# Optimization experiments

Hardware: AMD Instinct MI355X
Metric: run time of the kernel (lower is better)

Reference implementation:

```python
"""Hybrid decoder trunk: DEPTH=2 post-norm (DeepNorm) layers.
Layer 0 (even): one combined input projection feeds two parallel head groups,
  A = stick-breaking attention (8 heads x 128) and
  B = multi-scale causal pooling mixer (4 channel groups x 256, windows 2/4/8/16).
  Each group is multiplied by its own SiLU gate path, then the groups are
  concatenated and passed through one output projection.
Layer 1 (odd): C = RWKV-7 time mixing (32 heads x 64) with a SiLU gate path.
Every layer: x <- LayerNorm(alpha * x + sublayer(x)), alpha = (2*DEPTH)^(1/4).
Input x: (BATCH, SEQ, D_MODEL) float32. Output: (BATCH, SEQ, D_MODEL).
"""
import jax, jax.numpy as jnp
from jax import lax

D_MODEL = 2048
BATCH = 4
SEQ = 4096
DEPTH = 2

SB_HEADS = 8
SB_HEAD_DIM = 128
SB_WIDTH = SB_HEADS * SB_HEAD_DIM
POOL_WINDOWS = (2, 4, 8, 16)
POOL_GROUPS = len(POOL_WINDOWS)
POOL_WIDTH = D_MODEL - SB_WIDTH
POOL_GROUP_DIM = POOL_WIDTH // POOL_GROUPS
MIX_WIDTH = SB_WIDTH + POOL_WIDTH
EVEN_IN = 4 * SB_WIDTH + 2 * POOL_WIDTH
BLOCK_Q = 128

RWKV_HEAD_DIM = 64
RWKV_HEADS = D_MODEL // RWKV_HEAD_DIM
DECAY_LORA = 96
ICLR_LORA = 96
GN_EPS = 64e-5
L2_EPS = 1e-12

LN_EPS = 1e-5
DEEPNORM_ALPHA = (2 * DEPTH) ** 0.25
DEEPNORM_BETA = (8 * DEPTH) ** -0.25
N_EVEN = (DEPTH + 1) // 2
N_ODD = DEPTH // 2


def layer_norm(x, g, b):
    xf = x.astype(jnp.float32)
    mean = jnp.mean(xf, axis=-1, keepdims=True)
    var = jnp.mean(jnp.square(xf - mean), axis=-1, keepdims=True)
    return ((xf - mean) * lax.rsqrt(var + LN_EPS) * g + b).astype(x.dtype)


def stick_breaking_attention(q, k, v):
    S = q.shape[2]
    scale = SB_HEAD_DIM ** -0.5
    outs = []
    for start in range(0, S, BLOCK_Q):
        end = start + BLOCK_Q
        qb = q[:, :, start:end].astype(jnp.float32)
        kb = k[:, :, :end].astype(jnp.float32)
        vb = v[:, :, :end]
        z = jnp.einsum('bhqd,bhkd->bhqk', qb, kb) * scale
        t_idx = start + jnp.arange(BLOCK_Q)[:, None]
        s_idx = jnp.arange(end)[None, :]
        causal = s_idx < t_idx
        log_keep = jnp.where(causal, jax.nn.log_sigmoid(-z), 0.0)
        later = lax.cumsum(log_keep, axis=3, reverse=True) - log_keep
        weights = jnp.where(causal, jnp.exp(jax.nn.log_sigmoid(z) + later), 0.0)
        outs.append(jnp.einsum('bhqk,bhkd->bhqd', weights.astype(vb.dtype), vb))
    return jnp.concatenate(outs, axis=2)


def multiscale_pool(u, w_pool, pool_scale):
    B_, S, _ = u.shape
    ug = u.reshape(B_, S, POOL_GROUPS, POOL_GROUP_DIM).astype(jnp.float32)
    c0 = jnp.concatenate([jnp.zeros_like(ug[:, :1]), jnp.cumsum(ug, axis=1)], axis=1)
    pos = jnp.arange(1, S + 1, dtype=jnp.float32)
    outs = []
    for g, w in enumerate(POOL_WINDOWS):
        cg = c0[:, :, g]
        lower = jnp.concatenate([jnp.zeros_like(cg[:, :w - 1]), cg[:, :S - w + 1]], axis=1)
        count = jnp.minimum(pos, float(w))[None, :, None]
        outs.append((cg[:, 1:] - lower) / count - ug[:, :, g])
    pooled = jnp.stack(outs, axis=2)
    mixed = jnp.einsum('bsgc,gcd->bsgd', pooled, w_pool.astype(jnp.float32))
    return (mixed.reshape(B_, S, POOL_WIDTH) * pool_scale).astype(u.dtype)


def even_layer(x, w_in, w_pool, pool_scale, w_out):
    B_, S, _ = x.shape
    h = x @ w_in
    q, k, v, g_a, u, g_b = jnp.split(
        h, [SB_WIDTH, 2 * SB_WIDTH, 3 * SB_WIDTH, 4 * SB_WIDTH, 4 * SB_WIDTH + POOL_WIDTH], axis=-1)

    def heads(t):
        return t.reshape(B_, S, SB_HEADS, SB_HEAD_DIM).transpose(0, 2, 1, 3)

    o_a = stick_breaking_attention(heads(q), heads(k), heads(v))
    o_a = o_a.transpose(0, 2, 1, 3).reshape(B_, S, SB_WIDTH)
    o_b = multiscale_pool(u, w_pool, pool_scale)
    mixed = jnp.concatenate([o_a * jax.nn.silu(g_a), o_b * jax.nn.silu(g_b)], axis=-1)
    return mixed @ w_out


def wkv7_scan(r, w, k, v, kk, a):
    B_, S, H, N = r.shape

    def step(state, inp):
        r_t, w_t, k_t, v_t, kk_t, a_t = inp
        sa = jnp.einsum('bhvk,bhk->bhv', state, -kk_t)
        state = (state * w_t[:, :, None, :]
                 + sa[..., None] * (kk_t * a_t)[:, :, None, :]
                 + v_t[..., None] * k_t[:, :, None, :])
        return state, jnp.einsum('bhvk,bhk->bhv', state, r_t)

    xs = (jnp.moveaxis(r, 1, 0), jnp.moveaxis(w, 1, 0), jnp.moveaxis(k, 1, 0),
          jnp.moveaxis(v, 1, 0), jnp.moveaxis(kk, 1, 0), jnp.moveaxis(a, 1, 0))
    state0 = jnp.zeros((B_, H, N, N), jnp.float32)
    _, out = lax.scan(step, state0, xs)
    return jnp.moveaxis(out, 0, 1)


def odd_layer(x, mu, w_r, w_k, w_v, w_g, w0, w1, w2, a0, a1, a2, k_k, k_a, r_k, gn_w, gn_b, w_o):
    B_, S, D = x.shape
    H, N = RWKV_HEADS, RWKV_HEAD_DIM
    f32 = jnp.float32
    x_prev = jnp.pad(x, ((0, 0), (1, 0), (0, 0)))[:, :S]
    xx = x_prev - x
    xr = x + xx * mu[0]
    xw = x + xx * mu[1]
    xk = x + xx * mu[2]
    xv = x + xx * mu[3]
    xa = x + xx * mu[4]
    xg = x + xx * mu[5]
    r = (xr @ w_r).astype(f32)
    k = (xk @ w_k).astype(f32)
    v = (xv @ w_v).astype(f32)
    g = (xg @ w_g).astype(f32)
    w_log = -jax.nn.softplus(-(w0 + jnp.tanh(xw @ w1) @ w2).astype(f32)) - 0.5
    decay = jnp.exp(-jnp.exp(w_log))
    a = jax.nn.sigmoid((a0 + (xa @ a1) @ a2).astype(f32))
    kk = (k * k_k).reshape(B_, S, H, N)
    kk = kk / jnp.maximum(jnp.sqrt(jnp.sum(kk * kk, axis=-1, keepdims=True)), L2_EPS)
    k = k * (1.0 + (a - 1.0) * k_a)
    r = r.reshape(B_, S, H, N)
    k = k.reshape(B_, S, H, N)
    v = v.reshape(B_, S, H, N)
    o = wkv7_scan(r, decay.reshape(B_, S, H, N), k, v, kk, a.reshape(B_, S, H, N))
    mean = jnp.mean(o, axis=-1, keepdims=True)
    var = jnp.mean(jnp.square(o - mean), axis=-1, keepdims=True)
    o = ((o - mean) * lax.rsqrt(var + GN_EPS)).reshape(B_, S, D) * gn_w + gn_b
    bonus = jnp.sum(r * k * r_k, axis=-1, keepdims=True) * v
    o = (o + bonus.reshape(B_, S, D)) * jax.nn.silu(g)
    return o.astype(x.dtype) @ w_o


def setup_inputs(seed: int = 0) -> dict:
    key = jax.random.key(seed)
    ks = list(jax.random.split(key, 32))
    f32 = jnp.float32

    def nrm(i, shape, scale):
        return scale * jax.random.normal(ks[i], shape, f32)

    def unif(i, shape, lo, hi):
        return jax.random.uniform(ks[i], shape, f32, lo, hi)

    D = D_MODEL
    H, N = RWKV_HEADS, RWKV_HEAD_DIM
    return {
        'x': nrm(0, (BATCH, SEQ, D), 1.0),
        'ev_w_in': nrm(1, (N_EVEN, D, EVEN_IN), D ** -0.5),
        'ev_w_pool': nrm(2, (N_EVEN, POOL_GROUPS, POOL_GROUP_DIM, POOL_GROUP_DIM), POOL_GROUP_DIM ** -0.5),
        'ev_pool_scale': 1.0 + nrm(3, (N_EVEN, POOL_WIDTH), 0.1),
        'ev_w_out': nrm(4, (N_EVEN, MIX_WIDTH, D), DEEPNORM_BETA * MIX_WIDTH ** -0.5),
        'od_mu': unif(5, (N_ODD, 6, D), 0.0, 1.0),
        'od_w_r': nrm(6, (N_ODD, D, D), D ** -0.5),
        'od_w_k': nrm(7, (N_ODD, D, D), D ** -0.5),
        'od_w_v': nrm(8, (N_ODD, D, D), D ** -0.5),
        'od_w_g': nrm(9, (N_ODD, D, D), D ** -0.5),
        'od_w0': unif(10, (N_ODD, D), -6.0, 1.0),
        'od_w1': nrm(11, (N_ODD, D, DECAY_LORA), D ** -0.5),
        'od_w2': nrm(12, (N_ODD, DECAY_LORA, D), 0.5 * DECAY_LORA ** -0.5),
        'od_a0': nrm(13, (N_ODD, D), 0.1),
        'od_a1': nrm(14, (N_ODD, D, ICLR_LORA), D ** -0.5),
        'od_a2': nrm(15, (N_ODD, ICLR_LORA, D), 0.5 * ICLR_LORA ** -0.5),
        'od_k_k': 0.85 + nrm(16, (N_ODD, D), 0.05),
        'od_k_a': 1.0 + nrm(17, (N_ODD, D), 0.05),
        'od_r_k': nrm(18, (N_ODD, H, N), 0.1),
        'od_gn_w': 1.0 + nrm(19, (N_ODD, D), 0.05),
        'od_gn_b': nrm(20, (N_ODD, D), 0.02),
        'od_w_o': nrm(21, (N_ODD, D, D), DEEPNORM_BETA * D ** -0.5),
        'ln_g': 1.0 + nrm(22, (DEPTH, D), 0.02),
        'ln_b': nrm(23, (DEPTH, D), 0.02),
    }


def reference(x, ev_w_in, ev_w_pool, ev_pool_scale, ev_w_out,
              od_mu, od_w_r, od_w_k, od_w_v, od_w_g, od_w0, od_w1, od_w2,
              od_a0, od_a1, od_a2, od_k_k, od_k_a, od_r_k, od_gn_w, od_gn_b, od_w_o,
              ln_g, ln_b):
    for layer in range(DEPTH):
        j = layer // 2
        if layer % 2 == 0:
            y = even_layer(x, ev_w_in[j], ev_w_pool[j], ev_pool_scale[j], ev_w_out[j])
        else:
            y = odd_layer(x, od_mu[j], od_w_r[j], od_w_k[j], od_w_v[j], od_w_g[j],
                          od_w0[j], od_w1[j], od_w2[j], od_a0[j], od_a1[j], od_a2[j],
                          od_k_k[j], od_k_a[j], od_r_k[j], od_gn_w[j], od_gn_b[j], od_w_o[j])
        x = layer_norm(DEEPNORM_ALPHA * x + y, ln_g[layer], ln_b[layer])
    return x
```

## Files before the change

### kernel.hip

```cpp
#include <hip/hip_runtime.h>
#include <hip/hip_bf16.h>
#include <cstdio>
#include <cstdint>

#ifndef MK_N_LAUNCHES
#define MK_N_LAUNCHES 1
#endif

namespace pg8 {
#define PG8_LAS __attribute__((address_space(3)))
typedef unsigned short bf16_t;
typedef short bf16x8 __attribute__((ext_vector_type(8)));
typedef float f32x4 __attribute__((ext_vector_type(4)));
typedef float f32x2 __attribute__((ext_vector_type(2)));
typedef unsigned u32x4 __attribute__((ext_vector_type(4)));
constexpr int BM = 256, BK = 64, HALF = 128, HTB = HALF * BK * 2, STAGE_BYTES = 8 * HTB, NXCD = 8, WGM = 8;

__host__ __device__ __forceinline__ int lds_byte(int r, int c) { const int st = (r >> 4) * 2 + (c >> 5), rr = r & 15, cc = c & 31, ob = rr * 64 + cc * 2; return st * 1024 + (ob ^ (((ob >> 9) & 1) << 5)); }
__host__ __device__ __forceinline__ void stage_rc(int b, int& R, int& C) { const int st = b / 1024, sb = b % 1024, swz = sb ^ (((sb >> 9) & 1) << 5); R = (st >> 1) * 16 + swz / 64; C = (st & 1) * 32 + (swz % 64) / 2; }
__host__ __device__ __forceinline__ int perm32(int rho) { const int n = rho >> 4, i = rho & 15; return 8 * (i >> 2) + 4 * n + (i & 3); }

struct Unit { int pm, pn; };
struct Gemm { const bf16_t* A; const bf16_t* Bt; int M, N, K, lda, ldb; int asel; size_t astride; };
__device__ __forceinline__ const bf16_t* a_base(const Gemm& g, const Unit& u) {
// ... 81 lines not shown
                    v1[0] *= bf_lo(gb.z); v1[1] *= bf_hi(gb.z); v1[2] *= bf_lo(gb.w); v1[3] *= bf_hi(gb.w);
                    u32x4 w; w.x = cvt_pk_bf16(v0[0], v0[1]); w.y = cvt_pk_bf16(v0[2], v0[3]); w.z = cvt_pk_bf16(v1[0], v1[1]); w.w = cvt_pk_bf16(v1[2], v1[3]);
                    *(u32x4*)(MIX + row * 2048 + 1024 + col0 + bj * HALF) = w; }
                asm volatile("" ::: "memory"); }
    }
};
struct EpiY {
    static constexpr bool PERM = true;
    bf16_t* O;
    __device__ __forceinline__ void operator()(const f32x4 (&acc)[2][2][4][2], const Unit& u, int wr, int wc, int fr, int fq) const {
        const int row0 = u.pm * BM + wr * 64 + fr, col0 = u.pn * BM + wc * 32 + 8 * fq;
#pragma unroll
        for (int ai = 0; ai < 2; ++ai)
#pragma unroll
            for (int m = 0; m < 4; ++m) { bf16_t* rowp = O + (size_t)(row0 + ai * HALF + m * 16) * 2048 + col0;
#pragma unroll
                for (int bj = 0; bj < 2; ++bj) { const f32x4 v0 = acc[ai][bj][m][0], v1 = acc[ai][bj][m][1];
                    u32x4 w; w.x = cvt_pk_bf16(v0[0], v0[1]); w.y = cvt_pk_bf16(v0[2], v0[3]); w.z = cvt_pk_bf16(v1[0], v1[1]); w.w = cvt_pk_bf16(v1[2], v1[3]);
                    *(u32x4*)(rowp + bj * HALF) = w; } }
    }
};
struct Epi5 {
    static constexpr bool PERM = true;
    bf16_t* O4[4]; bf16_t* TL; unsigned* cnt; unsigned tgt;
    __device__ __forceinline__ bool wants_publish(const Unit& u) const { return u.pn >= 32; }
    __device__ __forceinline__ void publish(const Unit&) const { __builtin_amdgcn_fence(__ATOMIC_RELEASE, "agent"); __hip_atomic_fetch_add(cnt + 4, 1u, __ATOMIC_RELAXED, __HIP_MEMORY_SCOPE_AGENT); }
    __device__ __forceinline__ void before(const Unit& u, int tid) const {
        if (u.pn >= 32) return;
        const int a = u.pn >> 3;
        if (tid == 0) { __hip_atomic_fetch_add(cnt + a, 1u, __ATOMIC_RELAXED, __HIP_MEMORY_SCOPE_AGENT);
            if (a >= 1) { unsigned sp = 0; while (__hip_atomic_load(cnt + a - 1, __ATOMIC_RELAXED, __HIP_MEMORY_SCOPE_AGENT) < tgt) { __builtin_amdgcn_s_sleep(4); if (++sp > (1u << 22)) break; } } }
        if (a >= 1) __builtin_amdgcn_s_barrier();
    }
    __device__ __forceinline__ void operator()(const f32x4 (&acc)[2][2][4][2], const Unit& u, int wr, int wc, int fr, int fq) const {
        const int row0 = u.pm * BM + wr * 64 + fr, ct = wc * 32 + 8 * fq;
#pragma unroll
        for (int ai = 0; ai < 2; ++ai)
#pragma unroll
            for (int m = 0; m < 4; ++m) { const size_t row = (size_t)(row0 + ai * HALF + m * 16);
#pragma unroll
                for (int bj = 0; bj < 2; ++bj) { f32x4 v0 = acc[ai][bj][m][0], v1 = acc[ai][bj][m][1]; const int c = ct + bj * HALF;
                    bf16_t* dst;
                    if (u.pn < 32) { const int arr = u.pn >> 3; dst = (arr == 0 ? O4[0] : arr == 1 ? O4[1] : arr == 2 ? O4[2] : O4[3]) + row * 2048 + (u.pn & 7) * BM + c;
                        if (arr == 3) {
#pragma unroll
                            for (int e = 0; e < 4; ++e) { v0[e] = siluf_(v0[e]); v1[e] = siluf_(v1[e]); } } }
                    else if (u.pn == 32) { if (c >= 128) continue; dst = TL + row * 256 + c;
#pragma unroll
                        for (int e = 0; e < 4; ++e) { v0[e] = tanhf_(v0[e]); v1[e] = tanhf_(v1[e]); } }
                    else { if (c >= 128) continue; dst = TL + row * 256 + 128 + c; }
                    u32x4 w; w.x = cvt_pk_bf16(v0[0], v0[1]); w.y = cvt_pk_bf16(v0[2], v0[3]); w.z = cvt_pk_bf16(v1[0], v1[1]); w.w = cvt_pk_bf16(v1[2], v1[3]);
                    *(u32x4*)dst = w; } }
    }
};
// ... 2 lines not shown
struct Epi6 {
    static constexpr bool PERM = true;
    unsigned short* LOGW; unsigned short* AA; const float* w0; const float* a0;
    __device__ __forceinline__ void operator()(const f32x4 (&acc)[2][2][4][2], const Unit& u, int wr, int wc, int fr, int fq) const {
        const int row0 = u.pm * BM + wr * 64 + fr; const bool isw = u.pn < 8;
        const int col0 = (u.pn & 7) * BM + wc * 32 + 8 * fq; unsigned short* O = isw ? LOGW : AA; const float* bias = isw ? w0 : a0; const float sc = isw ? -0.6065306597126334f : 1.0f;
#pragma unroll
        for (int bj = 0; bj < 2; ++bj) { const f32x4 b0 = *(const f32x4*)(bias + col0 + bj * HALF), b1 = *(const f32x4*)(bias + col0 + bj * HALF + 4);
#pragma unroll
            for (int ai = 0; ai < 2; ++ai)
#pragma unroll
                for (int m = 0; m < 4; ++m) { f32x4 v0 = acc[ai][bj][m][0] + b0, v1 = acc[ai][bj][m][1] + b1;
#pragma unroll
                    for (int e = 0; e < 4; ++e) { v0[e] = sc * sigmoidf_(v0[e]); v1[e] = sc * sigmoidf_(v1[e]); }
                    u32x4 w; w.x = pk_h2(v0[0], v0[1]); w.y = pk_h2(v0[2], v0[3]); w.z = pk_h2(v1[0], v1[1]); w.w = pk_h2(v1[2], v1[3]);
                    *(u32x4*)(O + (size_t)(row0 + ai * HALF + m * 16) * 2048 + col0 + bj * HALF) = w; } }
    }
};
template <class Epi, class Sched, bool ALIGN_EPI = true, bool PRE = false, bool PUB = false>
__device__ __forceinline__ void gemm_phase(PG8_LAS unsigned char* lds, const Gemm g, const Sched& S, const Epi& E) {
    int tid = threadIdx.x; asm volatile("" : "+v"(tid));
    const int wid = __builtin_amdgcn_readfirstlane(tid >> 6), lane = tid & 63, wr = wid >> 2, wc = wid & 3, fr = lane & 15, fq = lane >> 4;
    const int K = g.K, nt = K / BK;
    unsigned voffA[2], voffB[2];
#pragma unroll
    for (int i = 0; i < 2; ++i) { int R, C; stage_rc(tid * 16 + i * 8192, R, C); const int Rb = Epi::PERM ? ((R & ~31) + perm32(R & 31)) : R;
        voffA[i] = (unsigned)(R * g.lda + C) * 2u; voffB[i] = (unsigned)(Rb * g.ldb + C) * 2u; }
    const size_t kstep = (size_t)(BK * 2);
    const size_t hstepA = (size_t)HALF * g.lda * 2, hstepB = (size_t)HALF * g.ldb * 2;
    const size_t tstepA = 2 * hstepA, tstepB = 2 * hstepB;
    const unsigned ldsw = (unsigned)wid * 1024u;
    const int aoff = lds_byte(wr * 64 + fr, fq * 8), boff = lds_byte(wc * 32 + fr, fq * 8);
#define PG8_SA(b, h) (((b) * 2 + (h)) * HTB)
#define PG8_SB(b, h) ((4 + (b) * 2 + (h)) * HTB)
#define PG8_STAGE(bufoff, gbase, voff) do { _Pragma("unroll") for (int _i = 0; _i < 2; ++_i) \
        __builtin_amdgcn_global_load_lds((const unsigned*)((const char*)(gbase) + (voff)[_i]), (PG8_LAS unsigned*)(lds + (bufoff) + ldsw + _i * 8192), 16, 0, 0); } while (0)
#define PG8_LDA(dst, b, h) do { _Pragma("unroll") for (int m = 0; m < 4; ++m) _Pragma("unroll") for (int k = 0; k < 2; ++k) dst[m][k] = *(const PG8_LAS bf16x8*)(lds + PG8_SA(b, h) + aoff + m * 2048 + k * 1024); } while (0)
#define PG8_LDB(dst, b, h) do { _Pragma("unroll") for (int n = 0; n < 2; ++n) _Pragma("unroll") for (int k = 0; k < 2; ++k) dst[n][k] = *(const PG8_LAS bf16x8*)(lds + PG8_SB(b, h) + boff + n * 2048 + k * 1024); } while (0)
#define PG8_MMA(ai, bj, At, Bt) do { __builtin_amdgcn_s_setprio(1); _Pragma("unroll") for (int m = 0; m < 4; ++m) _Pragma("unroll") for (int n = 0; n < 2; ++n) _Pragma("unroll") for (int k = 0; k < 2; ++k) \
        acc[ai][bj][m][n] = __builtin_amdgcn_mfma_f32_16x16x32_bf16(Bt[n][k], At[m][k], acc[ai][bj][m][n], 0, 0, 0); __builtin_amdgcn_s_setprio(0); } while (0)
#define PG8_WAIT_V(n) asm volatile("s_waitcnt vmcnt(" #n ")" ::: "memory")
#define PG8_WAIT_L(n) asm volatile("s_waitcnt lgkmcnt(" #n ")" ::: "memory")
#define PG8_BAR __builtin_amdgcn_s_barrier()
#define PG8_SCHED __builtin_amdgcn_sched_barrier(0)
    Unit cur, nxt; int ui = 0;
    if (!S.next(0, cur)) return;
    f32x4 acc[2][2][4][2];
#pragma unroll
    for (int a = 0; a < 2; ++a)
#pragma unroll
        for (int b = 0; b < 2; ++b)
#pragma unroll
            for (int m = 0; m < 4; ++m)
#pragma unroll
                for (int n = 0; n < 2; ++n) acc[a][b][m][n] = (f32x4){0.f, 0.f, 0.f, 0.f};
    bf16x8 At[4][2], B0[2][2], B1[2][2];
    const char* cA = (const char*)a_base(g, cur) + (size_t)cur.pm * tstepA; const char* cB = (const char*)g.Bt + (size_t)cur.pn * tstepB;
    PG8_STAGE(PG8_SB(0, 0), cB, voffB); PG8_STAGE(PG8_SB(0, 1), cB + hstepB, voffB); PG8_STAGE(PG8_SA(0, 0), cA, voffA); PG8_STAGE(PG8_SA(0, 1), cA + hstepA, voffA);
    if (wr == 1) PG8_BAR;
    PG8_WAIT_V(2); PG8_BAR;
    PG8_STAGE(PG8_SB(1, 0), cB + kstep, voffB); PG8_STAGE(PG8_SA(1, 0), cA + kstep, voffA); PG8_STAGE(PG8_SB(1, 1), cB + hstepB + kstep, voffB);
    PG8_WAIT_V(6); PG8_BAR;
    for (;;) {
        const bool has_next = S.next(ui + 1, nxt);
        const char* nA = has_next ? (const char*)a_base(g, nxt) + (size_t)nxt.pm * tstepA : cA; const char* nB = has_next ? (const char*)g.Bt + (size_t)nxt.pn * tstepB : cB;
        for (int t = 0; t < nt; t += 2) {
            const bool last = (t == nt - 2);
            const char* a1 = cA + (size_t)(t + 1) * kstep;
            const char* a2 = last ? nA : cA + (size_t)(t + 2) * kstep; const char* b2 = last ? nB : cB + (size_t)(t + 2) * kstep;
            const char* a3 = a2 + kstep; const char* b3 = b2 + kstep;
            PG8_LDB(B0, 0, 0); PG8_LDB(B1, 0, 1); PG8_SCHED; PG8_LDA(At, 0, 0); PG8_STAGE(PG8_SA(1, 1), a1 + hstepA, voffA);
            PG8_WAIT_V(8); PG8_WAIT_L(0); PG8_BAR; PG8_MMA(0, 0, At, B0); PG8_MMA(0, 1, At, B1); PG8_BAR; PG8_SCHED;
            PG8_LDA(At, 0, 1); PG8_STAGE(PG8_SB(0, 0), b2, voffB); PG8_STAGE(PG8_SB(0, 1), b2 + hstepB, voffB); PG8_STAGE(PG8_SA(0, 0), a2, voffA);
            PG8_WAIT_V(8); PG8_WAIT_L(0); PG8_BAR; PG8_MMA(1, 0, At, B0); PG8_MMA(1, 1, At, B1); PG8_BAR; PG8_SCHED;
            PG8_LDB(B0, 1, 0); PG8_LDB(B1, 1, 1); PG8_SCHED; PG8_LDA(At, 1, 0); PG8_STAGE(PG8_SA(0, 1), a2 + hstepA, voffA);
            PG8_WAIT_V(8); PG8_WAIT_L(0); PG8_BAR; PG8_MMA(0, 0, At, B0); PG8_MMA(0, 1, At, B1); PG8_BAR; PG8_SCHED;
            PG8_LDA(At, 1, 1); PG8_STAGE(PG8_SB(1, 0), b3, voffB); PG8_STAGE(PG8_SB(1, 1), b3 + hstepB, voffB); PG8_STAGE(PG8_SA(1, 0), a3, voffA);
            PG8_WAIT_V(8); PG8_WAIT_L(0); PG8_BAR; PG8_MMA(1, 0, At, B0); PG8_MMA(1, 1, At, B1); PG8_BAR; PG8_SCHED;
        }
        if constexpr (ALIGN_EPI) { if (wr == 0) PG8_BAR; }
        if constexpr (PRE) E.before(cur, tid);
        { int l2 = lane; asm volatile("" : "+v"(l2)); E(acc, cur, wr, wc, l2 & 15, l2 >> 4); }
        if constexpr (PUB) { if (E.wants_publish(cur)) {
            PG8_WAIT_V(0); PG8_BAR; PG8_BAR; if (wid == 0 && lane == 0) E.publish(cur); } }
        if (!has_next) break;
#pragma unroll
        for (int a = 0; a < 2; ++a)
#pragma unroll
            for (int b = 0; b < 2; ++b)
#pragma unroll
                for (int m = 0; m < 4; ++m)
#pragma unroll
                    for (int n = 0; n < 2; ++n) acc[a][b][m][n] = (f32x4){0.f, 0.f, 0.f, 0.f};
        cur = nxt; cA = nA; cB = nB; ++ui;
        if constexpr (ALIGN_EPI) { if (wr == 1) PG8_BAR; }
    }
    PG8_WAIT_V(0);
    if constexpr (!ALIGN_EPI) { if (wr == 0) PG8_BAR; }
    PG8_BAR;
#undef PG8_SA
#undef PG8_SB
#undef PG8_STAGE
#undef PG8_LDA
#undef PG8_LDB
#undef PG8_MMA
#undef PG8_WAIT_V
#undef PG8_WAIT_L
#undef PG8_BAR
#undef PG8_SCHED
}
}

namespace sba {
using bf16 = __hip_bfloat16;
typedef short bf16x8 __attribute__((ext_vector_type(8)));
typedef short s16x4 __attribute__((ext_vector_type(4)));
typedef float f32x16 __attribute__((ext_vector_type(16)));
typedef float f32x4 __attribute__((ext_vector_type(4)));
typedef unsigned u32x4 __attribute__((ext_vector_type(4)));
constexpr int NW = 8, QBLK = 32, KVBLK = 64, QB = NW * QBLK, D = 128;
constexpr int PIN = 6144, POUT = 2048;
constexpr int SHM_V = KVBLK * D * 2, SHM_K = KVBLK * D * 2;
// ... 161 lines not shown
#undef STEP
}
#undef ROW
#undef VMW
#undef SLOAD_H
#undef SWRITE_H
#undef KSWZ
#undef SBAR
}

constexpr int NWAVES = 8;
constexpr int N_LAUNCHES = MK_N_LAUNCHES;
constexpr int N_PHASES = 12;
constexpr int BATCH = 4, SEQ = 4096, DM = 2048, M = BATCH * SEQ, MH = M / 2;
constexpr int EVEN_IN = 6144;
constexpr float LN_EPS = 1e-5f, GN_EPS = 64e-5f;
constexpr float ALPHA = 1.4142135623730951f;
constexpr int N2CAT = 4 * DM + 512;

constexpr size_t MiB = 1u << 20;
constexpr size_t WS_CTL = 0, CTL_ZERO_BYTES = 1 * MiB;
constexpr size_t WS_W2CAT = 1 * MiB, WS_WOT = 35 * MiB, WS_L2T = 43 * MiB, WS_STATS = 45 * MiB, WS_D = 46 * MiB;
constexpr size_t WS_WINT = WS_D, WS_WOUTT = WS_D + 24 * MiB, WS_WPOOLT = WS_D + 32 * MiB, WS_XB = WS_D + 33 * MiB, WS_MIX = WS_XB, WS_H = WS_D + 97 * MiB, WS_POOLED = WS_D + 289 * MiB;
constexpr size_t WS_XMIX = WS_D, WS_K2 = WS_D, WS_V2 = WS_D + 64 * MiB, WS_SG = WS_D + 128 * MiB, WS_OG = WS_D + 192 * MiB, WS_AA = WS_D + 256 * MiB, WS_LOGW = WS_D + 320 * MiB;
constexpr size_t WS_R = WS_D + 384 * MiB, WS_TL = WS_D + 448 * MiB, WS_END = WS_D + 456 * MiB;
constexpr size_t WS_Y0 = WS_R;
constexpr size_t WS_GRING = WS_W2CAT;
constexpr size_t WS_Y1 = WS_LOGW;
static_assert(WS_POOLED + 32 * MiB <= WS_END && WS_END <= 512 * MiB, "d_ws map");
constexpr int CW_TMO = 0, CW_CODE = 1, CW_BAR = 4096, CW_ACNT = 8192, CW_GFL = 16384;

constexpr int RING_OFF = 0, RING_BYTES = 159744;
constexpr int LDSCTL_OFF = RING_BYTES, MISC_OFF = LDSCTL_OFF + 320;
constexpr int LDS_BYTES = 163840;

#define GAS __attribute__((address_space(1)))
#define LAS __attribute__((address_space(3)))
typedef unsigned short bf16;
typedef unsigned v4u __attribute__((ext_vector_type(4)));
typedef unsigned v2u __attribute__((ext_vector_type(2)));
typedef float f32x4 __attribute__((ext_vector_type(4)));
typedef float f32x2v __attribute__((ext_vector_type(2)));
typedef GAS unsigned gu32;
#define RLX_AGENT __ATOMIC_RELAXED, __HIP_MEMORY_SCOPE_AGENT
#define LDS_WAIT() asm volatile("s_waitcnt lgkmcnt(0)" ::: "memory")
#define VM_WAIT() asm volatile("s_waitcnt vmcnt(0)" ::: "memory")
__device__ __forceinline__ unsigned f2bf(float f) { unsigned u = __builtin_bit_cast(unsigned, f); return (u + 0x7fffu + ((u >> 16) & 1u)) >> 16; }
__device__ __forceinline__ unsigned pk2(float lo, float hi) { return pg8::cvt_pk_bf16(lo, hi); }
// ... 57 lines not shown
            __builtin_amdgcn_fence(__ATOMIC_ACQUIRE, "agent");
            asm volatile("s_waitcnt vmcnt(0)" ::: "memory");
        }
    }
    __syncthreads();
}

struct Frame {
    LAS unsigned char* lds;
    volatile LAS unsigned* MISC;
    gu32* ctl;
    int vcu, G;
};
#define PHASE_TID() int tid_ = threadIdx.x; asm volatile("" : "+v"(tid_)); const int tid = tid_, lane = tid & 63, wave = __builtin_amdgcn_readfirstlane(tid >> 6); (void)lane; (void)wave
__device__ __forceinline__ float wave_sum(float v) {
#pragma unroll
    for (int o = 1; o < 64; o <<= 1) v += __shfl_xor(v, o);
    return v;
}
__device__ __forceinline__ void p0_transpose_item(const float* W, int N, bf16* WT, int ldwt, int row_off, LAS float* scr, int item, int lane) {
    const int nblk = N / 32, kb = item / nblk, nb = item % nblk, k0 = 64 * kb, n0 = 32 * nb;
    { const int kk8 = lane >> 3, c4 = lane & 7; f32x4 t[8];
#pragma unroll
      for (int i = 0; i < 8; ++i) t[i] = *(const GAS f32x4*)(W + (size_t)(k0 + 8 * i + kk8) * N + n0 + 4 * c4);
#pragma unroll
      for (int i = 0; i < 8; ++i) { LAS float* d = scr + (8 * i + kk8) * 33 + 4 * c4; d[0] = t[i].x; d[1] = t[i].y; d[2] = t[i].z; d[3] = t[i].w; } }
    LDS_WAIT(); asm volatile("" ::: "memory");
    const int c = lane & 7;
#pragma unroll
    for (int j = 0; j < 4; ++j) { const int n = (lane >> 3) + 8 * j; const LAS float* s = scr + (8 * c) * 33 + n;
        v4u o; o.x = pk2(s[0 * 33], s[1 * 33]); o.y = pk2(s[2 * 33], s[3 * 33]); o.z = pk2(s[4 * 33], s[5 * 33]); o.w = pk2(s[6 * 33], s[7 * 33]);
        *(GAS v4u*)(WT + (size_t)(row_off + n0 + n) * ldwt + k0 + 8 * c) = o; }
    LDS_WAIT(); asm volatile("" ::: "memory");
}

struct Args { const float* in[24]; float* out; unsigned char* ws; int ph_lo, ph_hi, li, pad; };

__device__ __forceinline__ void p0_prologue(Frame& F, const Args& a) {
    PHASE_TID();
    unsigned char* ws = a.ws;
    LAS float* scr = (LAS float*)(F.lds + RING_OFF + wave * 16384);
    const int gw = F.vcu * NWAVES + wave, NGW = F.G * NWAVES;
    bf16* WINT = (bf16*)(ws + WS_WINT); bf16* WPOOLT = (bf16*)(ws + WS_WPOOLT);
    constexpr int I_IN = (DM / 64) * (EVEN_IN / 32), I_POOL = (256 / 64) * (256 / 32);
    constexpr int NITEMS = I_IN + 4 * I_POOL;
    for (int it = gw; it < NITEMS; it += NGW) {
        int r = it;
        if (r < I_IN) { p0_transpose_item(a.in[1], EVEN_IN, WINT, DM, 0, scr, r, lane); continue; } r -= I_IN;
        { const int g = r / I_POOL; p0_transpose_item(a.in[2] + (size_t)g * 65536, 256, WPOOLT + (size_t)g * 65536, 256, 0, scr, r % I_POOL, lane); }
    }
    const int gt = F.vcu * (NWAVES * 64) + tid, NGT = F.G * NWAVES * 64;
    { const float* x = a.in[0]; bf16* XB = (bf16*)(ws + WS_XB);
      for (size_t i = (size_t)gt * 2; i < (size_t)M * DM / 8; i += (size_t)2 * NGT) {
          const f32x4 u0 = *(const GAS f32x4*)(x + i * 8), u1 = *(const GAS f32x4*)(x + i * 8 + 4), u2 = *(const GAS f32x4*)(x + i * 8 + 8), u3 = *(const GAS f32x4*)(x + i * 8 + 12);
          *(GAS v4u*)(XB + i * 8) = (v4u){pk2(u0.x, u0.y), pk2(u0.z, u0.w), pk2(u1.x, u1.y), pk2(u1.z, u1.w)};
          *(GAS v4u*)(XB + i * 8 + 8) = (v4u){pk2(u2.x, u2.y), pk2(u2.z, u2.w), pk2(u3.x, u3.y), pk2(u3.z, u3.w)}; } }
}
__device__ __forceinline__ void late_weights(Frame& F, const Args& a) {
    PHASE_TID();
    unsigned char* ws = a.ws;
    LAS float* scr = (LAS float*)(F.lds + RING_OFF + wave * 16384);
    const int gw = F.vcu * NWAVES + wave, NGW = F.G * NWAVES;
    bf16* WOUTT = (bf16*)(ws + WS_WOUTT); bf16* W2CAT = (bf16*)(ws + WS_W2CAT);
    constexpr int I_SQ = (DM / 64) * (DM / 32), I_LORA = (DM / 64) * (96 / 32);
    constexpr int NITEMS = 5 * I_SQ + 2 * I_LORA;
    for (int it = gw; it < NITEMS; it += NGW) {
        int r = it;
        if (r < I_SQ) { p0_transpose_item(a.in[4], DM, WOUTT, DM, 0, scr, r, lane); continue; } r -= I_SQ;
        if (r < 4 * I_SQ) { const int w = r / I_SQ; p0_transpose_item(a.in[6 + w], DM, W2CAT, DM, w * DM, scr, r % I_SQ, lane); continue; } r -= 4 * I_SQ;
        if (r < I_LORA) { p0_transpose_item(a.in[11], 96, W2CAT, DM, 4 * DM, scr, r, lane); continue; } r -= I_LORA;
        p0_transpose_item(a.in[14], 96, W2CAT, DM, 4 * DM + 256, scr, r, lane);
    }
    const int gt = F.vcu * (NWAVES * 64) + tid, NGT = F.G * NWAVES * 64;
    for (int i = gt; i < 2 * 160 * (DM / 8); i += NGT) { const int blk = i / (160 * (DM / 8)), rr = (i / (DM / 8)) % 160, c8 = i % (DM / 8);
        *(GAS v4u*)(W2CAT + (size_t)(4 * DM + blk * 256 + 96 + rr) * DM + c8 * 8) = (v4u){0u, 0u, 0u, 0u}; }
    { bf16* L2T = (bf16*)(ws + WS_L2T); const float* w2 = a.in[12]; const float* a2 = a.in[15];
      for (int i = gt; i < 4096 * 16; i += NGT) { const int n = i % 4096, c8 = i / 4096; const int k0 = c8 * 8; float v[8];
#pragma unroll
          for (int e = 0; e < 8; ++e) { const int k = k0 + e; float x = 0.f;
// ... 40 lines not shown
#pragma unroll
    for (int j = 0; j < 4; ++j) { const int c = 8 * lane + 512 * j; f32x4 x0, x1;
        if (XBF) { const v4u xw = *(const GAS v4u*)((const bf16*)xr + c); x0 = (f32x4){bflo(xw.x), bfhi(xw.x), bflo(xw.y), bfhi(xw.y)}; x1 = (f32x4){bflo(xw.z), bfhi(xw.z), bflo(xw.w), bfhi(xw.w)}; }
        else { x0 = *(const GAS f32x4*)(xr + c); x1 = *(const GAS f32x4*)(xr + c + 4); }
        const v4u y = *(const GAS v4u*)(yr + c);
        v.a[j] = x0 * ALPHA + (f32x4){bflo(y.x), bfhi(y.x), bflo(y.y), bfhi(y.y)}; v.b[j] = x1 * ALPHA + (f32x4){bflo(y.z), bfhi(y.z), bflo(y.w), bfhi(y.w)};
        s += ((v.a[j].x + v.a[j].y) + (v.a[j].z + v.a[j].w)) + ((v.b[j].x + v.b[j].y) + (v.b[j].z + v.b[j].w)); }
    const float mean = wave_sum(s) * (1.f / DM); float s2 = 0.f;
#pragma unroll
    for (int j = 0; j < 4; ++j) { v.a[j] = v.a[j] - mean; v.b[j] = v.b[j] - mean;
        s2 += ((v.a[j].x * v.a[j].x + v.a[j].y * v.a[j].y) + (v.a[j].z * v.a[j].z + v.a[j].w * v.a[j].w)) + ((v.b[j].x * v.b[j].x + v.b[j].y * v.b[j].y) + (v.b[j].z * v.b[j].z + v.b[j].w * v.b[j].w)); }
    const float rstd = __builtin_amdgcn_rsqf(wave_sum(s2) * (1.f / DM) + LN_EPS);
#pragma unroll
    for (int j = 0; j < 4; ++j) { v.a[j] = v.a[j] * rstd * G.a[j] + B.a[j]; v.b[j] = v.b[j] * rstd * G.b[j] + B.b[j]; }
}
template <bool XBF = false>
__device__ __forceinline__ void ln_row_ld(const float* xr, const bf16* yr, const float* lg, const float* lb, int lane, Row32& v) {
    asm volatile("" : "+s"(lg), "+s"(lb));
    Row32 G, B;
#pragma unroll
    for (int j = 0; j < 4; ++j) { const int c = 8 * lane + 512 * j; G.a[j] = *(const f32x4*)(lg + c); G.b[j] = *(const f32x4*)(lg + c + 4); B.a[j] = *(const f32x4*)(lb + c); B.b[j] = *(const f32x4*)(lb + c + 4); }
    ln_row<XBF>(xr, yr, G, B, lane, v);
}
__device__ __forceinline__ void load_row32(const float* p, int lane, Row32& r) {
#pragma unroll
    for (int j = 0; j < 4; ++j) { const int c = 8 * lane + 512 * j; r.a[j] = *(const f32x4*)(p + c); r.b[j] = *(const f32x4*)(p + c + 4); }
}
__device__ __forceinline__ void ln_mix_phase(Frame& F, const Args& a) {
    const float* X = a.in[0]; const bf16* Y0 = (const bf16*)(a.ws + WS_Y0); float* X1 = a.out; bf16* XMIX = (bf16*)(a.ws + WS_XMIX);
    const float* lg = a.in[22]; const float* lb = a.in[23]; const float* mu = a.in[5];
    PHASE_TID();
    const int gw = F.vcu * NWAVES + wave, NGW = F.G * NWAVES;
    constexpr int STRIP = 4;
    for (int sidx = gw; sidx < M / STRIP; sidx += NGW) {
        const int r0 = sidx * STRIP;
        Row32 prev;
        if ((r0 & (SEQ - 1)) == 0) {
#pragma unroll
            for (int j = 0; j < 4; ++j) { prev.a[j] = (f32x4){0.f, 0.f, 0.f, 0.f}; prev.b[j] = (f32x4){0.f, 0.f, 0.f, 0.f}; }
        } else ln_row_ld(X + (size_t)(r0 - 1) * DM, Y0 + (size_t)(r0 - 1) * DM, lg, lb, lane, prev);
        for (int rr = 0; rr < STRIP; ++rr) {
            const int row = r0 + rr; Row32 v;
            ln_row_ld(X + (size_t)row * DM, Y0 + (size_t)row * DM, lg, lb, lane, v);
            const size_t orow = (size_t)row * DM;
#pragma unroll
            for (int j = 0; j < 4; ++j) { const int c = 8 * lane + 512 * j;
                *(GAS v4u*)((bf16*)(X1 + (size_t)row * DM) + c) = (v4u){pk2(v.a[j].x, v.a[j].y), pk2(v.a[j].z, v.a[j].w), pk2(v.b[j].x, v.b[j].y), pk2(v.b[j].z, v.b[j].w)};
                const f32x4 xa = prev.a[j] - v.a[j], xb = prev.b[j] - v.b[j];
#pragma unroll
                for (int q = 0; q < 6; ++q) { const int mrow = (q == 0) ? 0 : (q == 1) ? 2 : (q == 2) ? 3 : (q == 3) ? 5 : (q == 4) ? 1 : 4;
                    const f32x4 m0 = *(const f32x4*)(mu + (size_t)mrow * DM + c), m1 = *(const f32x4*)(mu + (size_t)mrow * DM + c + 4); const f32x4 o0 = v.a[j] + xa * m0, o1 = v.b[j] + xb * m1;
                    *(GAS v4u*)(XMIX + (size_t)q * M * DM + orow + c) = (v4u){pk2(o0.x, o0.y), pk2(o0.z, o0.w), pk2(o1.x, o1.y), pk2(o1.z, o1.w)}; }
                prev.a[j] = v.a[j]; prev.b[j] = v.b[j]; asm volatile("" ::: "memory"); }
        }
    }
}
__device__ __forceinline__ void final_ln_phase(Frame& F, const Args& a) {
    float* X1 = a.out; const bf16* Y1 = (const bf16*)(a.ws + WS_Y1); const float* lg = a.in[22] + DM; const float* lb = a.in[23] + DM;
    PHASE_TID();
    const int gw = F.vcu * NWAVES + wave, NGW = F.G * NWAVES;
    for (int row = gw; row < M; row += NGW) {
        Row32 v; ln_row_ld<true>(X1 + (size_t)row * DM, Y1 + (size_t)row * DM, lg, lb, lane, v);
#pragma unroll
        for (int j = 0; j < 4; ++j) { const int c = 8 * lane + 512 * j; *(GAS f32x4*)(X1 + (size_t)row * DM + c) = v.a[j]; *(GAS f32x4*)(X1 + (size_t)row * DM + c + 4) = v.b[j]; }
    }
}

namespace wkv {
constexpr int NSLOT_ = 8;
typedef short bf16x8 __attribute__((ext_vector_type(8)));
typedef float f32x16 __attribute__((ext_vector_type(16)));
typedef float f32x4 __attribute__((ext_vector_type(4)));
typedef unsigned u32x4 __attribute__((ext_vector_type(4)));
typedef unsigned u32x2 __attribute__((ext_vector_type(2)));
typedef _Float16 h16x2 __attribute__((ext_vector_type(2)));
constexpr int O_KR = 0, O_BGT = 4096, O_KGT = 6144, O_VT = 8192, O_AM = 10240, O_LC = 11264, O_GC = 12288, O_BON = 12544, SLOT = 12608;
constexpr int OENT = 4096 + 64;
constexpr int NPREP = 6, L_SLOTS = 0, L_BK = NSLOT_ * SLOT, L_ORING = L_BK + NPREP * 4096, L_FLAGS = L_ORING + NSLOT_ * OENT, L_END = L_FLAGS + 256;
constexpr int NSLOT = 8;
constexpr float L2E = 1.4426950408889634f;
__device__ __forceinline__ int kr_off(int row, int chunk) { return row * 128 + ((chunk ^ ((row >> 1) & 7)) << 4); }
__device__ __forceinline__ int t_off(int row, int half) { return row * 32 + ((half ^ ((row >> 3) & 1)) << 4); }
typedef float f32x2_t __attribute__((ext_vector_type(2))); typedef __bf16 bf16x2_t __attribute__((ext_vector_type(2)));
__device__ __forceinline__ unsigned cvtpk(float lo, float hi) { f32x2_t v = {lo, hi}; bf16x2_t b = __builtin_convertvector(v, bf16x2_t); return __builtin_bit_cast(unsigned, b); }
__device__ __forceinline__ int rho(int j, int h) { return (j & 3) + 8 * (j >> 2) + 4 * h; }
// ... 516 lines not shown
                    const int qb = pass ? 15 - x : x; sba::BlockRef br;
                    br.P0 = qb * 256; br.Q = Hb + (rowbase + br.P0) * 6144 + h * 128; br.K = Kp; br.V = Vp; br.G = Hb + (rowbase + br.P0) * 6144 + 3072 + h * 128; br.O = Mb + (rowbase + br.P0) * 2048 + h * 128;
                    sba::sb_block(br, (char*)lds + RING_OFF);
                }
            }
        }
#endif
        if (!weights_first) { __syncthreads(); late_weights(F, args); }
        }
        if (BOTH(2)) GRID_BAR();
    }

    if (IN(3)) { REPS(3) {
        pg8::Gemm g{MIX, (const bf16*)(ws + WS_WOUTT), M, DM, DM, DM, DM, 0, 0};
        pg8::StaticOrder S; S.init(M, DM, F.G, (int)blockIdx.x);
        pg8::EpiY E{(bf16*)(ws + WS_Y0)};
        pg8::gemm_phase<pg8::EpiY, pg8::StaticOrder>(F.lds + RING_OFF, g, S, E); }
        if (BOTH(3)) GRID_BAR();
    }

    if (IN(4)) { REPS(4) ln_mix_phase(F, args); if (BOTH(4)) GRID_BAR(); }

    if (IN(5)) { REPS(5) {
        pg8::Gemm g{(const bf16*)(ws + WS_XMIX), (const bf16*)(ws + WS_W2CAT), M, N2CAT, DM, DM, DM, 2, (size_t)M * DM};
        pg8::ArrayOrder S; S.init(M, F.G, (int)blockIdx.x);
        pg8::Epi5 E{{(bf16*)(ws + WS_R), (bf16*)(ws + WS_K2), (bf16*)(ws + WS_V2), (bf16*)(ws + WS_SG)}, (bf16*)(ws + WS_TL), (unsigned*)(F.ctl + CW_ACNT), (unsigned)((M / 256) * 8)};
        pg8::gemm_phase<pg8::Epi5, pg8::ArrayOrder, true, true, true>(F.lds + RING_OFF, g, S, E);
        { unsigned* acnt = (unsigned*)(F.ctl + CW_ACNT);
          if (threadIdx.x == 0) { unsigned sp = 0; while (__hip_atomic_load(acnt + 4, __ATOMIC_RELAXED, __HIP_MEMORY_SCOPE_AGENT) < (unsigned)(2 * (M / 256))) { __builtin_amdgcn_s_sleep(4); if (++sp > (1u << 22)) break; } }
          __syncthreads(); __builtin_amdgcn_fence(__ATOMIC_ACQUIRE, "agent");
          pg8::Gemm g8{(const bf16*)(ws + WS_TL), (const bf16*)(ws + WS_L2T), M, 4096, 128, 256, 128, 3, 128};
          pg8::TailOrder S8; S8.init(F.G, (int)blockIdx.x, 2 * (M / 256));
          pg8::Epi6 E8{(unsigned short*)(ws + WS_LOGW), (unsigned short*)(ws + WS_AA), args.in[10], args.in[13]};
          pg8::gemm_phase<pg8::Epi6, pg8::TailOrder>(F.lds + RING_OFF, g8, S8, E8); } }
        if (BOTH(5)) GRID_BAR();
    }

    if (IN(9)) { REPS(9) { if (F.G >= 2 * BATCH * 32) scan_phase_split(F, args); else scan_phase(F, args); } if (BOTH(9)) GRID_BAR(); }

    if (IN(10)) {
        pg8::Gemm g{(const bf16*)(ws + WS_OG), (const bf16*)(ws + WS_WOT), M, DM, DM, DM, DM, 0, 0};
        pg8::StaticOrder S; S.init(M, DM, F.G, (int)blockIdx.x);
        pg8::EpiY E{(bf16*)(ws + WS_Y1)};
        pg8::gemm_phase<pg8::EpiY, pg8::StaticOrder>(F.lds + RING_OFF, g, S, E);
        if (BOTH(10)) GRID_BAR();
    }

    if (IN(11)) { final_ln_phase(F, args); }
#undef IN
// ... 25 lines not shown
```

Before: 1.705 ms.

## Rotate GEMM K order per block, pad activation strides, cache LN params in LDS

Several unrelated memory-side tweaks land together. The GEMM K loop now starts at a block-dependent rotation, so concurrent blocks hit different K slices and contend less on memory channels. The six XMIX/activation buffers get an odd padded stride (AST) to avoid channel aliasing. LayerNorm gamma/beta and the mix coefficients are staged once in LDS instead of being reloaded per row, and the bf16 X copy is interleaved. Conversion, transpose loads and XMIX stores use nontemporal hints, and Epi5 caches which dependency counters it has already seen so it does not spin on them again. The main risks are subtle correctness issues with the rotation mask, which assumes nt is a power of two, and with the interleaved X layout.

```diff
diff --git a/kernel.hip b/kernel.hip
--- a/kernel.hip
+++ b/kernel.hip
@@ -127,14 +127,15 @@
 };
 struct Epi5 {
     static constexpr bool PERM = true;
-    bf16_t* O4[4]; bf16_t* TL; unsigned* cnt; unsigned tgt;
+    bf16_t* O4[4]; bf16_t* TL; unsigned* cnt; unsigned tgt; volatile PG8_LAS unsigned* seen;
     __device__ __forceinline__ bool wants_publish(const Unit& u) const { return u.pn >= 32; }
     __device__ __forceinline__ void publish(const Unit&) const { __builtin_amdgcn_fence(__ATOMIC_RELEASE, "agent"); __hip_atomic_fetch_add(cnt + 4, 1u, __ATOMIC_RELAXED, __HIP_MEMORY_SCOPE_AGENT); }
     __device__ __forceinline__ void before(const Unit& u, int tid) const {
         if (u.pn >= 32) return;
         const int a = u.pn >> 3;
         if (tid == 0) { __hip_atomic_fetch_add(cnt + a, 1u, __ATOMIC_RELAXED, __HIP_MEMORY_SCOPE_AGENT);
-            if (a >= 1) { unsigned sp = 0; while (__hip_atomic_load(cnt + a - 1, __ATOMIC_RELAXED, __HIP_MEMORY_SCOPE_AGENT) < tgt) { __builtin_amdgcn_s_sleep(4); if (++sp > (1u << 22)) break; } } }
+            if (a >= 1 && seen[a - 1] == 0u) { unsigned sp = 0; while (__hip_atomic_load(cnt + a - 1, __ATOMIC_RELAXED, __HIP_MEMORY_SCOPE_AGENT) < tgt) { __builtin_amdgcn_s_sleep(4); if (++sp > (1u << 22)) break; }
+                seen[a - 1] = 1u; } }
         if (a >= 1) __builtin_amdgcn_s_barrier();
     }
     __device__ __forceinline__ void operator()(const f32x4 (&acc)[2][2][4][2], const Unit& u, int wr, int wc, int fr, int fq) const {
@@ -183,6 +184,8 @@
     int tid = threadIdx.x; asm volatile("" : "+v"(tid));
     const int wid = __builtin_amdgcn_readfirstlane(tid >> 6), lane = tid & 63, wr = wid >> 2, wc = wid & 3, fr = lane & 15, fq = lane >> 4;
     const int K = g.K, nt = K / BK;
+    const int kmask = nt - 1, rot = ((int)(((unsigned)blockIdx.x & 7u) * (unsigned)nt) >> 3) + (nt >= 32 ? (int)((blockIdx.x >> 3) & 3u) : 0);
+#define PG8_KO(s_) ((size_t)(((s_) + rot) & kmask) * kstep)
     unsigned voffA[2], voffB[2];
 #pragma unroll
     for (int i = 0; i < 2; ++i) { int R, C; stage_rc(tid * 16 + i * 8192, R, C); const int Rb = Epi::PERM ? ((R & ~31) + perm32(R & 31)) : R;
@@ -217,19 +220,20 @@
                 for (int n = 0; n < 2; ++n) acc[a][b][m][n] = (f32x4){0.f, 0.f, 0.f, 0.f};
     bf16x8 At[4][2], B0[2][2], B1[2][2];
     const char* cA = (const char*)a_base(g, cur) + (size_t)cur.pm * tstepA; const char* cB = (const char*)g.Bt + (size_t)cur.pn * tstepB;
-    PG8_STAGE(PG8_SB(0, 0), cB, voffB); PG8_STAGE(PG8_SB(0, 1), cB + hstepB, voffB); PG8_STAGE(PG8_SA(0, 0), cA, voffA); PG8_STAGE(PG8_SA(0, 1), cA + hstepA, voffA);
+    PG8_STAGE(PG8_SB(0, 0), cB + PG8_KO(0), voffB); PG8_STAGE(PG8_SB(0, 1), cB + hstepB + PG8_KO(0), voffB); PG8_STAGE(PG8_SA(0, 0), cA + PG8_KO(0), voffA); PG8_STAGE(PG8_SA(0, 1), cA + hstepA + PG8_KO(0), voffA);
     if (wr == 1) PG8_BAR;
     PG8_WAIT_V(2); PG8_BAR;
-    PG8_STAGE(PG8_SB(1, 0), cB + kstep, voffB); PG8_STAGE(PG8_SA(1, 0), cA + kstep, voffA); PG8_STAGE(PG8_SB(1, 1), cB + hstepB + kstep, voffB);
+    PG8_STAGE(PG8_SB(1, 0), cB + PG8_KO(1), voffB); PG8_STAGE(PG8_SA(1, 0), cA + PG8_KO(1), voffA); PG8_STAGE(PG8_SB(1, 1), cB + hstepB + PG8_KO(1), voffB);
     PG8_WAIT_V(6); PG8_BAR;
     for (;;) {
         const bool has_next = S.next(ui + 1, nxt);
         const char* nA = has_next ? (const char*)a_base(g, nxt) + (size_t)nxt.pm * tstepA : cA; const char* nB = has_next ? (const char*)g.Bt + (size_t)nxt.pn * tstepB : cB;
         for (int t = 0; t < nt; t += 2) {
             const bool last = (t == nt - 2);
-            const char* a1 = cA + (size_t)(t + 1) * kstep;
-            const char* a2 = last ? nA : cA + (size_t)(t + 2) * kstep; const char* b2 = last ? nB : cB + (size_t)(t + 2) * kstep;
-            const char* a3 = a2 + kstep; const char* b3 = b2 + kstep;
+            const char* a1 = cA + PG8_KO(t + 1);
+            const size_t o2 = last ? PG8_KO(0) : PG8_KO(t + 2), o3 = last ? PG8_KO(1) : PG8_KO(t + 3);
+            const char* a2 = (last ? nA : cA) + o2; const char* b2 = (last ? nB : cB) + o2;
+            const char* a3 = (last ? nA : cA) + o3; const char* b3 = (last ? nB : cB) + o3;
             PG8_LDB(B0, 0, 0); PG8_LDB(B1, 0, 1); PG8_SCHED; PG8_LDA(At, 0, 0); PG8_STAGE(PG8_SA(1, 1), a1 + hstepA, voffA);
             PG8_WAIT_V(8); PG8_WAIT_L(0); PG8_BAR; PG8_MMA(0, 0, At, B0); PG8_MMA(0, 1, At, B1); PG8_BAR; PG8_SCHED;
             PG8_LDA(At, 0, 1); PG8_STAGE(PG8_SB(0, 0), b2, voffB); PG8_STAGE(PG8_SB(0, 1), b2 + hstepB, voffB); PG8_STAGE(PG8_SA(0, 0), a2, voffA);
@@ -259,6 +263,7 @@
     PG8_WAIT_V(0);
     if constexpr (!ALIGN_EPI) { if (wr == 0) PG8_BAR; }
     PG8_BAR;
+#undef PG8_KO
 #undef PG8_SA
 #undef PG8_SB
 #undef PG8_STAGE
@@ -466,8 +471,9 @@
 constexpr size_t WS_CTL = 0, CTL_ZERO_BYTES = 1 * MiB;
 constexpr size_t WS_W2CAT = 1 * MiB, WS_WOT = 35 * MiB, WS_L2T = 43 * MiB, WS_STATS = 45 * MiB, WS_D = 46 * MiB;
 constexpr size_t WS_WINT = WS_D, WS_WOUTT = WS_D + 24 * MiB, WS_WPOOLT = WS_D + 32 * MiB, WS_XB = WS_D + 33 * MiB, WS_MIX = WS_XB, WS_H = WS_D + 97 * MiB, WS_POOLED = WS_D + 289 * MiB;
-constexpr size_t WS_XMIX = WS_D, WS_K2 = WS_D, WS_V2 = WS_D + 64 * MiB, WS_SG = WS_D + 128 * MiB, WS_OG = WS_D + 192 * MiB, WS_AA = WS_D + 256 * MiB, WS_LOGW = WS_D + 320 * MiB;
-constexpr size_t WS_R = WS_D + 384 * MiB, WS_TL = WS_D + 448 * MiB, WS_END = WS_D + 456 * MiB;
+constexpr size_t AST = 64 * MiB + 1 * MiB + 9472;
+constexpr size_t WS_XMIX = WS_D, WS_K2 = WS_D, WS_V2 = WS_D + AST, WS_SG = WS_D + 2 * AST, WS_OG = WS_D + 3 * AST, WS_AA = WS_D + 4 * AST, WS_LOGW = WS_D + 5 * AST;
+constexpr size_t WS_R = WS_D + 6 * AST, WS_TL = WS_D + 7 * AST, WS_END = WS_TL + 8 * MiB;
 constexpr size_t WS_Y0 = WS_R;
 constexpr size_t WS_GRING = WS_W2CAT;
 constexpr size_t WS_Y1 = WS_LOGW;
@@ -571,7 +577,7 @@
     const int nblk = N / 32, kb = item / nblk, nb = item % nblk, k0 = 64 * kb, n0 = 32 * nb;
     { const int kk8 = lane >> 3, c4 = lane & 7; f32x4 t[8];
 #pragma unroll
-      for (int i = 0; i < 8; ++i) t[i] = *(const GAS f32x4*)(W + (size_t)(k0 + 8 * i + kk8) * N + n0 + 4 * c4);
+      for (int i = 0; i < 8; ++i) t[i] = __builtin_nontemporal_load((const GAS f32x4*)(W + (size_t)(k0 + 8 * i + kk8) * N + n0 + 4 * c4));
 #pragma unroll
       for (int i = 0; i < 8; ++i) { LAS float* d = scr + (8 * i + kk8) * 33 + 4 * c4; d[0] = t[i].x; d[1] = t[i].y; d[2] = t[i].z; d[3] = t[i].w; } }
     LDS_WAIT(); asm volatile("" ::: "memory");
@@ -600,10 +606,13 @@
     }
     const int gt = F.vcu * (NWAVES * 64) + tid, NGT = F.G * NWAVES * 64;
     { const float* x = a.in[0]; bf16* XB = (bf16*)(ws + WS_XB);
-      for (size_t i = (size_t)gt * 2; i < (size_t)M * DM / 8; i += (size_t)2 * NGT) {
-          const f32x4 u0 = *(const GAS f32x4*)(x + i * 8), u1 = *(const GAS f32x4*)(x + i * 8 + 4), u2 = *(const GAS f32x4*)(x + i * 8 + 8), u3 = *(const GAS f32x4*)(x + i * 8 + 12);
-          *(GAS v4u*)(XB + i * 8) = (v4u){pk2(u0.x, u0.y), pk2(u0.z, u0.w), pk2(u1.x, u1.y), pk2(u1.z, u1.w)};
-          *(GAS v4u*)(XB + i * 8 + 8) = (v4u){pk2(u2.x, u2.y), pk2(u2.z, u2.w), pk2(u3.x, u3.y), pk2(u3.z, u3.w)}; } }
+      const int gwv = F.vcu * NWAVES + wave, NGWV = F.G * NWAVES;
+      for (int wb = gwv; wb < M * DM / 2048; wb += NGWV) {
+          const size_t e0 = (size_t)wb * 2048 + lane * 4; f32x4 u[8];
+#pragma unroll
+          for (int q = 0; q < 8; ++q) u[q] = __builtin_nontemporal_load((const GAS f32x4*)(x + e0 + q * 256));
+#pragma unroll
+          for (int q = 0; q < 8; ++q) *(GAS v2u*)(XB + e0 + q * 256) = (v2u){pk2(u[q].x, u[q].y), pk2(u[q].z, u[q].w)}; } }
 }
 __device__ __forceinline__ void late_weights(Frame& F, const Args& a) {
     PHASE_TID();
@@ -690,6 +699,19 @@
     for (int j = 0; j < 4; ++j) { const int c = 8 * lane + 512 * j; G.a[j] = *(const f32x4*)(lg + c); G.b[j] = *(const f32x4*)(lg + c + 4); B.a[j] = *(const f32x4*)(lb + c); B.b[j] = *(const f32x4*)(lb + c + 4); }
     ln_row<XBF>(xr, yr, G, B, lane, v);
 }
+__device__ __forceinline__ int cv_off(int c) { return ((((c >> 9) * 2 + ((c >> 2) & 1)) * 64 + ((c >> 3) & 63)) << 2) + (c & 3); }
+__device__ __forceinline__ void cv_fill(LAS float* dst, const float* src, int tid) {
+    for (int c4 = tid * 4; c4 < DM; c4 += NWAVES * 64 * 4) *(LAS f32x4*)(dst + cv_off(c4)) = *(const GAS f32x4*)(src + c4);
+}
+__device__ __forceinline__ void cv_row(const LAS float* v, int lane, Row32& r) {
+#pragma unroll
+    for (int j = 0; j < 4; ++j) { r.a[j] = *(const LAS f32x4*)(v + ((2 * j) * 64 + lane) * 4); r.b[j] = *(const LAS f32x4*)(v + ((2 * j + 1) * 64 + lane) * 4); }
+}
+template <bool XBF = false>
+__device__ __forceinline__ void ln_row_cv(const float* xr, const bf16* yr, const LAS float* cg, const LAS float* cb, int lane, Row32& v) {
+    Row32 G, B; cv_row(cg, lane, G); cv_row(cb, lane, B);
+    ln_row<XBF>(xr, yr, G, B, lane, v);
+}
 __device__ __forceinline__ void load_row32(const float* p, int lane, Row32& r) {
 #pragma unroll
     for (int j = 0; j < 4; ++j) { const int c = 8 * lane + 512 * j; r.a[j] = *(const f32x4*)(p + c); r.b[j] = *(const f32x4*)(p + c + 4); }
@@ -698,6 +720,11 @@
     const float* X = a.in[0]; const bf16* Y0 = (const bf16*)(a.ws + WS_Y0); float* X1 = a.out; bf16* XMIX = (bf16*)(a.ws + WS_XMIX);
     const float* lg = a.in[22]; const float* lb = a.in[23]; const float* mu = a.in[5];
     PHASE_TID();
+    LAS float* cv = (LAS float*)(F.lds + RING_OFF);
+    cv_fill(cv, lg, tid); cv_fill(cv + DM, lb, tid);
+#pragma unroll
+    for (int q = 0; q < 6; ++q) { const int mrow = (q == 0) ? 0 : (q == 1) ? 2 : (q == 2) ? 3 : (q == 3) ? 5 : (q == 4) ? 1 : 4; cv_fill(cv + (2 + q) * DM, mu + (size_t)mrow * DM, tid); }
+    LDS_WAIT(); __syncthreads();
     const int gw = F.vcu * NWAVES + wave, NGW = F.G * NWAVES;
     constexpr int STRIP = 4;
     for (int sidx = gw; sidx < M / STRIP; sidx += NGW) {
@@ -706,29 +733,32 @@
         if ((r0 & (SEQ - 1)) == 0) {
 #pragma unroll
             for (int j = 0; j < 4; ++j) { prev.a[j] = (f32x4){0.f, 0.f, 0.f, 0.f}; prev.b[j] = (f32x4){0.f, 0.f, 0.f, 0.f}; }
-        } else ln_row_ld(X + (size_t)(r0 - 1) * DM, Y0 + (size_t)(r0 - 1) * DM, lg, lb, lane, prev);
+        } else ln_row_cv(X + (size_t)(r0 - 1) * DM, Y0 + (size_t)(r0 - 1) * DM, cv, cv + DM, lane, prev);
         for (int rr = 0; rr < STRIP; ++rr) {
             const int row = r0 + rr; Row32 v;
-            ln_row_ld(X + (size_t)row * DM, Y0 + (size_t)row * DM, lg, lb, lane, v);
+            ln_row_cv(X + (size_t)row * DM, Y0 + (size_t)row * DM, cv, cv + DM, lane, v);
             const size_t orow = (size_t)row * DM;
 #pragma unroll
             for (int j = 0; j < 4; ++j) { const int c = 8 * lane + 512 * j;
-                *(GAS v4u*)((bf16*)(X1 + (size_t)row * DM) + c) = (v4u){pk2(v.a[j].x, v.a[j].y), pk2(v.a[j].z, v.a[j].w), pk2(v.b[j].x, v.b[j].y), pk2(v.b[j].z, v.b[j].w)};
+                *(GAS v4u*)((bf16*)(X1 + (size_t)row * DM) + ((row >> 3) & 1) * DM + c) = (v4u){pk2(v.a[j].x, v.a[j].y), pk2(v.a[j].z, v.a[j].w), pk2(v.b[j].x, v.b[j].y), pk2(v.b[j].z, v.b[j].w)};
                 const f32x4 xa = prev.a[j] - v.a[j], xb = prev.b[j] - v.b[j];
 #pragma unroll
-                for (int q = 0; q < 6; ++q) { const int mrow = (q == 0) ? 0 : (q == 1) ? 2 : (q == 2) ? 3 : (q == 3) ? 5 : (q == 4) ? 1 : 4;
-                    const f32x4 m0 = *(const f32x4*)(mu + (size_t)mrow * DM + c), m1 = *(const f32x4*)(mu + (size_t)mrow * DM + c + 4); const f32x4 o0 = v.a[j] + xa * m0, o1 = v.b[j] + xb * m1;
-                    *(GAS v4u*)(XMIX + (size_t)q * M * DM + orow + c) = (v4u){pk2(o0.x, o0.y), pk2(o0.z, o0.w), pk2(o1.x, o1.y), pk2(o1.z, o1.w)}; }
+                for (int q = 0; q < 6; ++q) {
+                    const f32x4 m0 = *(const LAS f32x4*)(cv + (2 + q) * DM + ((2 * j) * 64 + lane) * 4), m1 = *(const LAS f32x4*)(cv + (2 + q) * DM + ((2 * j + 1) * 64 + lane) * 4); const f32x4 o0 = v.a[j] + xa * m0, o1 = v.b[j] + xb * m1;
+                    __builtin_nontemporal_store((v4u){pk2(o0.x, o0.y), pk2(o0.z, o0.w), pk2(o1.x, o1.y), pk2(o1.z, o1.w)}, (GAS v4u*)(XMIX + (size_t)q * (AST / 2) + orow + c)); }
                 prev.a[j] = v.a[j]; prev.b[j] = v.b[j]; asm volatile("" ::: "memory"); }
         }
     }
+    __syncthreads();
 }
 __device__ __forceinline__ void final_ln_phase(Frame& F, const Args& a) {
     float* X1 = a.out; const bf16* Y1 = (const bf16*)(a.ws + WS_Y1); const float* lg = a.in[22] + DM; const float* lb = a.in[23] + DM;
     PHASE_TID();
+    LAS float* cv = (LAS float*)(F.lds + RING_OFF);
+    cv_fill(cv, lg, tid); cv_fill(cv + DM, lb, tid); LDS_WAIT(); __syncthreads();
     const int gw = F.vcu * NWAVES + wave, NGW = F.G * NWAVES;
     for (int row = gw; row < M; row += NGW) {
-        Row32 v; ln_row_ld<true>(X1 + (size_t)row * DM, Y1 + (size_t)row * DM, lg, lb, lane, v);
+        Row32 v; ln_row_cv<true>((const float*)((const bf16*)(X1 + (size_t)row * DM) + ((row >> 3) & 1) * DM), Y1 + (size_t)row * DM, cv, cv + DM, lane, v);
 #pragma unroll
         for (int j = 0; j < 4; ++j) { const int c = 8 * lane + 512 * j; *(GAS f32x4*)(X1 + (size_t)row * DM + c) = v.a[j]; *(GAS f32x4*)(X1 + (size_t)row * DM + c + 4) = v.b[j]; }
     }
@@ -1291,9 +1321,9 @@
     if (IN(4)) { REPS(4) ln_mix_phase(F, args); if (BOTH(4)) GRID_BAR(); }
 
     if (IN(5)) { REPS(5) {
-        pg8::Gemm g{(const bf16*)(ws + WS_XMIX), (const bf16*)(ws + WS_W2CAT), M, N2CAT, DM, DM, DM, 2, (size_t)M * DM};
+        pg8::Gemm g{(const bf16*)(ws + WS_XMIX), (const bf16*)(ws + WS_W2CAT), M, N2CAT, DM, DM, DM, 2, AST / 2};
         pg8::ArrayOrder S; S.init(M, F.G, (int)blockIdx.x);
-        pg8::Epi5 E{{(bf16*)(ws + WS_R), (bf16*)(ws + WS_K2), (bf16*)(ws + WS_V2), (bf16*)(ws + WS_SG)}, (bf16*)(ws + WS_TL), (unsigned*)(F.ctl + CW_ACNT), (unsigned)((M / 256) * 8)};
+        pg8::Epi5 E{{(bf16*)(ws + WS_R), (bf16*)(ws + WS_K2), (bf16*)(ws + WS_V2), (bf16*)(ws + WS_SG)}, (bf16*)(ws + WS_TL), (unsigned*)(F.ctl + CW_ACNT), (unsigned)((M / 256) * 8), (volatile LAS unsigned*)(F.MISC + 64)};
         pg8::gemm_phase<pg8::Epi5, pg8::ArrayOrder, true, true, true>(F.lds + RING_OFF, g, S, E);
         { unsigned* acnt = (unsigned*)(F.ctl + CW_ACNT);
           if (threadIdx.x == 0) { unsigned sp = 0; while (__hip_atomic_load(acnt + 4, __ATOMIC_RELAXED, __HIP_MEMORY_SCOPE_AGENT) < (unsigned)(2 * (M / 256))) { __builtin_amdgcn_s_sleep(4); if (++sp > (1u << 22)) break; } }
```

Result: faster. 1.596 ms, median of 2 (-6.4%).
